# Kernel tuning notes

Hardware: AMD Instinct MI355X
Metric: run time of the kernel (lower is better)

## Reference

```python
"""Hybrid bidirectional encoder block (Hymba-style parallel head groups).

One layer: x + W_out[concat(norm(dilated-window attention heads), norm(Fourier channel groups))]
applied to RMSNorm(x); then x + ConvGLU-FFN(RMSNorm(x)); final RMSNorm.

Inputs:
  x                (BATCH, SEQ, D_MODEL)
  norm_mix_gain    (DEPTH, D_MODEL)
  w_in             (DEPTH, D_MODEL, IN_PROJ_WIDTH)   single combined projection [q | k | v | fourier]
  attn_out_gain    (DEPTH, ATTN_WIDTH)
  rel_bias_table   (N_REL_BUCKETS, N_ATTN_HEADS)      shared by all layers
  fourier_w        (DEPTH, N_FOURIER_GROUPS, FOURIER_GROUP_DIM, FOURIER_GROUP_DIM)
  fourier_b        (DEPTH, N_FOURIER_GROUPS, FOURIER_GROUP_DIM)
  fourier_out_gain (DEPTH, FOURIER_WIDTH)
  w_out            (DEPTH, MIX_WIDTH, D_MODEL)
  norm_ffn_gain    (DEPTH, D_MODEL)
  w_gate, w_val    (DEPTH, D_MODEL, D_FF)
  conv_w           (DEPTH, CONV_WIDTH, D_FF)
  conv_b           (DEPTH, D_FF)
  w_down           (DEPTH, D_FF, D_MODEL)
  final_norm_gain  (D_MODEL,)
Output: (BATCH, SEQ, D_MODEL)
"""
import math
import jax, jax.numpy as jnp
from jax import lax

D_MODEL = 1024
BATCH = 8
SEQ = 4096
DEPTH = 1

HEAD_DIM = 64
N_ATTN_HEADS = 12
ATTN_WIDTH = N_ATTN_HEADS * HEAD_DIM
N_FOURIER_GROUPS = 4
FOURIER_GROUP_DIM = 64
FOURIER_WIDTH = N_FOURIER_GROUPS * FOURIER_GROUP_DIM
MIX_WIDTH = ATTN_WIDTH + FOURIER_WIDTH
IN_PROJ_WIDTH = 3 * ATTN_WIDTH + FOURIER_WIDTH
DILATED_PATTERNS = ((128, 1), (512, 4), (2048, 16))
N_REL_BUCKETS = 32
REL_MAX_DISTANCE = 1024
D_FF = 2816
CONV_WIDTH = 3
EPS = 1e-6
NEG_INF = -1e30


def _rms_norm(x, g):
    xf = x.astype(jnp.float32)
    y = xf * lax.rsqrt(jnp.mean(xf * xf, axis=-1, keepdims=True) + EPS)
    return (y * g.astype(jnp.float32)).astype(x.dtype)


def _t5_bucket(rel):
    """T5 bidirectional relative-position bucket; rel = key_pos - query_pos (int32)."""
    nb = N_REL_BUCKETS // 2
    max_exact = nb // 2
    ret = jnp.where(rel > 0, nb, 0)
    n = jnp.abs(rel)
    nf = jnp.maximum(n, 1).astype(jnp.float32)
    large = max_exact + (jnp.log(nf / max_exact) / math.log(REL_MAX_DISTANCE / max_exact)
                         * (nb - max_exact)).astype(jnp.int32)
    large = jnp.minimum(large, nb - 1)
    return ret + jnp.where(n < max_exact, n, large)


def _dilated_branch(q, k, v, rel_table, window, dilation):
    """Centred dilated window attention. q,k,v: (B,S,H,hd) float32.
    Query s attends to s + dilation*j, j in [-half, half], half = window/(2*dilation).
    Keys are gathered by stride: the sequence is split into `dilation` residue
    subsequences, on which the pattern is a dense band handled with banded blocks.
    Returns output (B,S,H,hd) and log softmax denominator (B,S,H)."""
    B, S, H, hd = q.shape
    half = window // (2 * dilation)
    L = S // dilation
    nb = -(-L // half)
    Lp = nb * half

    def to_sub(t, extra):
        t = t.reshape(B, L, dilation, H, hd).transpose(0, 2, 1, 3, 4)
        return jnp.pad(t, ((0, 0), (0, 0), (extra, Lp - L + extra), (0, 0), (0, 0)))

    def windows(t):
        blk = to_sub(t, half).reshape(B, dilation, nb + 2, half, H, hd)
        return jnp.concatenate([blk[:, :, :-2], blk[:, :, 1:-1], blk[:, :, 2:]], axis=3)

    qb = to_sub(q, 0).reshape(B, dilation, nb, half, H, hd)
    kw, vw = windows(k), windows(v)

    qi = jnp.arange(half)
    kj = jnp.arange(3 * half)
    rel = kj[None, :] - half - qi[:, None]
    kidx = (jnp.arange(nb)[:, None] - 1) * half + kj[None, :]
    mask = (jnp.abs(rel) <= half)[None] & ((kidx >= 0) & (kidx < L))[:, None, :]
    bias = rel_table[_t5_bucket(rel * dilation)].astype(jnp.float32).transpose(2, 0, 1)

    s = jnp.einsum('brnqhd,brnkhd->brnhqk', qb, kw) * (hd ** -0.5) + bias
    s = jnp.where(mask[:, None], s, NEG_INF)
    m = jnp.max(s, axis=-1, keepdims=True)
    p = jnp.exp(s - m)
    l = jnp.sum(p, axis=-1)
    o = jnp.einsum('brnhqk,brnkhd->brnqhd', p, vw) / l.transpose(0, 1, 2, 4, 3)[..., None]
    lse = (m[..., 0] + jnp.log(l)).transpose(0, 1, 2, 4, 3)

    o = o.reshape(B, dilation, Lp, H, hd)[:, :, :L].transpose(0, 2, 1, 3, 4).reshape(B, S, H, hd)
    lse = lse.reshape(B, dilation, Lp, H)[:, :, :L].transpose(0, 2, 1, 3).reshape(B, S, H)
    return o, lse


def _dilated_attention(q, k, v, rel_table):
    """LongNet mixture of dilations: branch outputs weighted by their softmax denominators."""
    outs, lses = [], []
    for window, dilation in DILATED_PATTERNS:
        o, lse = _dilated_branch(q, k, v, rel_table, window, dilation)
        outs.append(o)
        lses.append(lse)
    w = jax.nn.softmax(jnp.stack(lses, axis=0), axis=0)
    return jnp.sum(w[..., None] * jnp.stack(outs, axis=0), axis=0)


def _fourier_mix(u, w, b):
    """FNet mixing per channel group: Re(2-D DFT over (positions, group channels)), then linear map.
    u: (B,S,G,C)."""
    f = jnp.fft.fft2(u.astype(jnp.float32), axes=(1, 3), norm="ortho").real
    return jnp.einsum('bsgc,gcd->bsgd', f, w.astype(jnp.float32)) + b.astype(jnp.float32)


def _conv_glu_ffn(h, w_gate, w_val, conv_w, conv_b, w_down):
    g = h @ w_gate
    val = h @ w_val
    pad = CONV_WIDTH // 2
    g = lax.conv_general_dilated(
        g, conv_w.astype(g.dtype)[:, None, :], window_strides=(1,), padding=((pad, pad),),
        dimension_numbers=('NWC', 'WIO', 'NWC'), feature_group_count=D_FF) + conv_b
    return (jax.nn.silu(g) * val) @ w_down


def setup_inputs(seed: int = 0) -> dict:
    key = jax.random.key(seed)
    ks = jax.random.split(key, 20)
    nrm = lambda k, shape, scale: jax.random.normal(k, shape, jnp.float32) * scale
    gain = lambda k, shape: 1.0 + 0.01 * jax.random.normal(k, shape, jnp.float32)
    return {
        "x": nrm(ks[0], (BATCH, SEQ, D_MODEL), 1.0),
        "norm_mix_gain": gain(ks[1], (DEPTH, D_MODEL)),
        "w_in": nrm(ks[2], (DEPTH, D_MODEL, IN_PROJ_WIDTH), D_MODEL ** -0.5),
        "attn_out_gain": gain(ks[3], (DEPTH, ATTN_WIDTH)),
        "rel_bias_table": nrm(ks[4], (N_REL_BUCKETS, N_ATTN_HEADS), 0.5),
        "fourier_w": nrm(ks[5], (DEPTH, N_FOURIER_GROUPS, FOURIER_GROUP_DIM, FOURIER_GROUP_DIM), FOURIER_GROUP_DIM ** -0.5),
        "fourier_b": nrm(ks[6], (DEPTH, N_FOURIER_GROUPS, FOURIER_GROUP_DIM), 0.01),
        "fourier_out_gain": gain(ks[7], (DEPTH, FOURIER_WIDTH)),
        "w_out": nrm(ks[8], (DEPTH, MIX_WIDTH, D_MODEL), MIX_WIDTH ** -0.5),
        "norm_ffn_gain": gain(ks[9], (DEPTH, D_MODEL)),
        "w_gate": nrm(ks[10], (DEPTH, D_MODEL, D_FF), D_MODEL ** -0.5),
        "w_val": nrm(ks[11], (DEPTH, D_MODEL, D_FF), D_MODEL ** -0.5),
        "conv_w": nrm(ks[12], (DEPTH, CONV_WIDTH, D_FF), CONV_WIDTH ** -0.5),
        "conv_b": nrm(ks[13], (DEPTH, D_FF), 0.01),
        "w_down": nrm(ks[14], (DEPTH, D_FF, D_MODEL), D_FF ** -0.5),
        "final_norm_gain": gain(ks[15], (D_MODEL,)),
    }


def reference(x, norm_mix_gain, w_in, attn_out_gain, rel_bias_table, fourier_w, fourier_b,
              fourier_out_gain, w_out, norm_ffn_gain, w_gate, w_val, conv_w, conv_b, w_down,
              final_norm_gain):
    B, S, _ = x.shape
    for layer in range(DEPTH):
        h = _rms_norm(x, norm_mix_gain[layer])
        proj = h @ w_in[layer]
        q = proj[..., :ATTN_WIDTH].reshape(B, S, N_ATTN_HEADS, HEAD_DIM).astype(jnp.float32)
        k = proj[..., ATTN_WIDTH:2 * ATTN_WIDTH].reshape(B, S, N_ATTN_HEADS, HEAD_DIM).astype(jnp.float32)
        v = proj[..., 2 * ATTN_WIDTH:3 * ATTN_WIDTH].reshape(B, S, N_ATTN_HEADS, HEAD_DIM).astype(jnp.float32)
        u = proj[..., 3 * ATTN_WIDTH:].reshape(B, S, N_FOURIER_GROUPS, FOURIER_GROUP_DIM)

        attn = _dilated_attention(q, k, v, rel_bias_table).reshape(B, S, ATTN_WIDTH).astype(x.dtype)
        four = _fourier_mix(u, fourier_w[layer], fourier_b[layer]).reshape(B, S, FOURIER_WIDTH).astype(x.dtype)
        mixed = jnp.concatenate([_rms_norm(attn, attn_out_gain[layer]),
                                 _rms_norm(four, fourier_out_gain[layer])], axis=-1)
        x = x + mixed @ w_out[layer]

        h = _rms_norm(x, norm_ffn_gain[layer])
        x = x + _conv_glu_ffn(h, w_gate[layer], w_val[layer], conv_w[layer], conv_b[layer], w_down[layer])
    return _rms_norm(x, final_norm_gain)
```

## Files before the change

kernel.hip:

```cpp
#include <hip/hip_runtime.h>
#include <cstdio>
#include <cstdint>

namespace pg8 {
#define PG8_LAS __attribute__((address_space(3)))
typedef unsigned short bf16_t;
typedef short bf16x8 __attribute__((ext_vector_type(8)));
typedef float f32x4 __attribute__((ext_vector_type(4)));
typedef unsigned u32x4 __attribute__((ext_vector_type(4)));
typedef int i32x4 __attribute__((ext_vector_type(4)));
template <bool I8> struct AccT { typedef f32x4 type; };
template <> struct AccT<true> { typedef i32x4 type; };
constexpr int BM = 256, BK = 64, HALF = 128, HTB = HALF * BK * 2, STAGE_BYTES = 8 * HTB, NXCD = 8, WGM = 8;

__host__ __device__ __forceinline__ int lds_byte(int r, int c) { const int st = (r >> 4) * 2 + (c >> 5), rr = r & 15, cc = c & 31, ob = rr * 64 + cc * 2; return st * 1024 + (ob ^ (((ob >> 9) & 1) << 5)); }
__host__ __device__ __forceinline__ void stage_rc(int b, int& R, int& C) { const int st = b / 1024, sb = b % 1024, swz = sb ^ (((sb >> 9) & 1) << 5); R = (st >> 1) * 16 + swz / 64; C = (st & 1) * 32 + (swz % 64) / 2; }
__host__ __device__ __forceinline__ int perm32(int rho) { const int n = rho >> 4, i = rho & 15; return 8 * (i >> 2) + 4 * n + (i & 3); }

struct Unit { int pm, pn; };
struct Gemm { const bf16_t* A; const bf16_t* Bt; int M, N, K, lda; int ovl; };
__host__ __device__ __forceinline__ int ovl_row_base(int pm) { const int b = pm / 17, k = pm - 17 * b; return b * 4096 + (k ? 254 * k - 1 : 0); }

struct StaticOrder {
    int nM, nN, nwg, G, c;
    __host__ __device__ void init(int M, int N, int G_, int c_) { nM = M / BM; nN = N / BM; nwg = nM * nN; G = G_; c = c_; }
    __host__ __device__ bool next(int i, Unit& u) const {
        const long L = (long)i * G + c; if (L >= nwg) return false;
        int wgid = (int)L; { const int q = nwg / NXCD, r = nwg % NXCD, xcd = wgid % NXCD, off = wgid / NXCD; wgid = (xcd < r ? xcd * (q + 1) : r * (q + 1) + (xcd - r) * q) + off; }
        const int nig = WGM * nN, gid = wgid / nig, fm = gid * WGM, gsz = (nM - fm) < WGM ? (nM - fm) : WGM;
        u.pm = fm + ((wgid % nig) % gsz); u.pn = (wgid % nig) / gsz; return true;
    }
    __device__ __forceinline__ void a_ready(const Unit&) const {}
    __device__ __forceinline__ void done(const Unit&) const {}
};

typedef float f32x2v_t __attribute__((ext_vector_type(2))); typedef __bf16 bf16x2v_t __attribute__((ext_vector_type(2)));
__device__ __forceinline__ unsigned cvt_pk_bf16(float lo, float hi) { f32x2v_t v = {lo, hi}; bf16x2v_t b = __builtin_convertvector(v, bf16x2v_t); return __builtin_bit_cast(unsigned, b); }

struct EpiBf16 {
    static constexpr bool PERM = true, AFTER_DRAIN = false, MIDK = false, PREFETCH = false;
    bf16_t* O; int ldc;
    __device__ __forceinline__ void operator()(const f32x4 (&acc)[2][2][4][2], const Unit& u, int wr, int wc, int fr, int fq) const {
        const int row0 = u.pm * BM + wr * 64 + fr; const int col0 = u.pn * BM + wc * 32 + 8 * fq;
#pragma unroll
        for (int ai = 0; ai < 2; ++ai)
#pragma unroll
            for (int m = 0; m < 4; ++m) { bf16_t* rowp = O + (size_t)(row0 + ai * HALF + m * 16) * ldc + col0;
#pragma unroll
                for (int bj = 0; bj < 2; ++bj) { const f32x4 v0 = acc[ai][bj][m][0], v1 = acc[ai][bj][m][1];
                    u32x4 w; w.x = cvt_pk_bf16(v0[0], v0[1]); w.y = cvt_pk_bf16(v0[2], v0[3]); w.z = cvt_pk_bf16(v1[0], v1[1]); w.w = cvt_pk_bf16(v1[2], v1[3]);
                    *(u32x4*)(rowp + bj * HALF) = w; } }
    }
};

struct EpiBf16Row {
    static constexpr bool PERM = true, AFTER_DRAIN = false, MIDK = false, PREFETCH = false;
    bf16_t* O; int ldc; const float* rs;
    __device__ __forceinline__ void operator()(const f32x4 (&acc)[2][2][4][2], const Unit& u, int wr, int wc, int fr, int fq) const {
        const int row0 = u.pm * BM + wr * 64 + fr; const int col0 = u.pn * BM + wc * 32 + 8 * fq;
#pragma unroll
        for (int ai = 0; ai < 2; ++ai)
#pragma unroll
            for (int m = 0; m < 4; ++m) { const int row = row0 + ai * HALF + m * 16; const float r = rs[row]; bf16_t* rowp = O + (size_t)row * ldc + col0;
#pragma unroll
                for (int bj = 0; bj < 2; ++bj) { const f32x4 v0 = acc[ai][bj][m][0] * r, v1 = acc[ai][bj][m][1] * r;
                    u32x4 w; w.x = cvt_pk_bf16(v0[0], v0[1]); w.y = cvt_pk_bf16(v0[2], v0[3]); w.z = cvt_pk_bf16(v1[0], v1[1]); w.w = cvt_pk_bf16(v1[2], v1[3]);
                    *(u32x4*)(rowp + bj * HALF) = w; } }
    }
};
struct EpiResF32 {
    static constexpr bool PERM = false, AFTER_DRAIN = false, MIDK = false, PREFETCH = false;
    const float* base; float* out; int ldc;
    __device__ __forceinline__ void operator()(const f32x4 (&acc)[2][2][4][2], const Unit& u, int wr, int wc, int fr, int fq) const {
        const int col0 = u.pn * BM + wc * 32 + 4 * fq;
#pragma unroll
        for (int ai = 0; ai < 2; ++ai)
#pragma unroll
            for (int m = 0; m < 4; ++m) { const int r = u.pm * BM + ai * HALF + wr * 64 + m * 16 + fr; const size_t off = (size_t)r * ldc + col0;
#pragma unroll
                for (int bj = 0; bj < 2; ++bj)
#pragma unroll
                    for (int n = 0; n < 2; ++n) { const f32x4 bs = *(const f32x4*)(base + off + bj * HALF + n * 16); *(f32x4*)(out + off + bj * HALF + n * 16) = bs + acc[ai][bj][m][n]; } }
    }
};


struct EpiX1 {
    static constexpr bool PERM = true, AFTER_DRAIN = false, MIDK = false, PREFETCH = false;
    const float* base; bf16_t* O; int ldc; float* ss;
    __device__ __forceinline__ void operator()(const f32x4 (&acc)[2][2][4][2], const Unit& u, int wr, int wc, int fr, int fq) const {
        const int row0 = u.pm * BM + wr * 64 + fr; const int col0 = u.pn * BM + wc * 32 + 8 * fq;
#pragma unroll
        for (int ai = 0; ai < 2; ++ai)
#pragma unroll
            for (int m = 0; m < 4; ++m) { const int row = row0 + ai * HALF + m * 16; const size_t off = (size_t)row * ldc + col0; float q = 0.f;
#pragma unroll
                for (int bj = 0; bj < 2; ++bj) { const f32x4 v0 = *(const f32x4*)(base + off + bj * HALF) + acc[ai][bj][m][0], v1 = *(const f32x4*)(base + off + bj * HALF + 4) + acc[ai][bj][m][1];
                    q += (v0[0] * v0[0] + v0[1] * v0[1]) + (v0[2] * v0[2] + v0[3] * v0[3]) + (v1[0] * v1[0] + v1[1] * v1[1]) + (v1[2] * v1[2] + v1[3] * v1[3]);
                    u32x4 w; w.x = cvt_pk_bf16(v0[0], v0[1]); w.y = cvt_pk_bf16(v0[2], v0[3]); w.z = cvt_pk_bf16(v1[0], v1[1]); w.w = cvt_pk_bf16(v1[2], v1[3]);
                    *(u32x4*)(O + off + bj * HALF) = w; }
                q += __shfl_xor(q, 16); q += __shfl_xor(q, 32);
                if (fq == 0) ss[(size_t)row * 16 + u.pn * 4 + wc] = q; }
    }
};
struct EpiX2 {
    static constexpr bool PERM = true, AFTER_DRAIN = false, MIDK = false, PREFETCH = false;
    bf16_t* X; int ldc; float* ss;
    __device__ __forceinline__ void operator()(const f32x4 (&acc)[2][2][4][2], const Unit& u, int wr, int wc, int fr, int fq) const {
        const int row0 = u.pm * BM + wr * 64 + fr; const int col0 = u.pn * BM + wc * 32 + 8 * fq;
#pragma unroll
        for (int ai = 0; ai < 2; ++ai)
#pragma unroll
            for (int m = 0; m < 4; ++m) { const int row = row0 + ai * HALF + m * 16; const size_t off = (size_t)row * ldc + col0; float q = 0.f;
#pragma unroll
                for (int bj = 0; bj < 2; ++bj) { const u32x4 xb = *(const u32x4*)(X + off + bj * HALF);
                    f32x4 v0, v1; v0[0] = __builtin_bit_cast(float, xb.x << 16); v0[1] = __builtin_bit_cast(float, xb.x & 0xffff0000u); v0[2] = __builtin_bit_cast(float, xb.y << 16); v0[3] = __builtin_bit_cast(float, xb.y & 0xffff0000u);
                    v1[0] = __builtin_bit_cast(float, xb.z << 16); v1[1] = __builtin_bit_cast(float, xb.z & 0xffff0000u); v1[2] = __builtin_bit_cast(float, xb.w << 16); v1[3] = __builtin_bit_cast(float, xb.w & 0xffff0000u);
                    v0 = v0 + acc[ai][bj][m][0]; v1 = v1 + acc[ai][bj][m][1];
                    q += (v0[0] * v0[0] + v0[1] * v0[1]) + (v0[2] * v0[2] + v0[3] * v0[3]) + (v1[0] * v1[0] + v1[1] * v1[1]) + (v1[2] * v1[2] + v1[3] * v1[3]);
                    u32x4 w; w.x = cvt_pk_bf16(v0[0], v0[1]); w.y = cvt_pk_bf16(v0[2], v0[3]); w.z = cvt_pk_bf16(v1[0], v1[1]); w.w = cvt_pk_bf16(v1[2], v1[3]);
                    *(u32x4*)(X + off + bj * HALF) = w; }
                q += __shfl_xor(q, 16); q += __shfl_xor(q, 32);
                if (fq == 0) ss[(size_t)row * 16 + u.pn * 4 + wc] = q; }
    }
};
struct EpiBf16Rs {
    static constexpr bool PERM = true, AFTER_DRAIN = false, MIDK = false, PREFETCH = false;
    bf16_t* O; int ldc; const float* ss; float inv_n, eps;
    __device__ __forceinline__ void operator()(const f32x4 (&acc)[2][2][4][2], const Unit& u, int wr, int wc, int fr, int fq) const {
        const int row0 = u.pm * BM + wr * 64 + fr; const int col0 = u.pn * BM + wc * 32 + 8 * fq;
#pragma unroll
        for (int ai = 0; ai < 2; ++ai)
#pragma unroll
            for (int m = 0; m < 4; ++m) { const int row = row0 + ai * HALF + m * 16; const f32x4* sp = (const f32x4*)(ss + (size_t)row * 16);
                const f32x4 s4 = (sp[0] + sp[1]) + (sp[2] + sp[3]); const float rs = 1.0f / sqrtf(((s4[0] + s4[1]) + (s4[2] + s4[3])) * inv_n + eps);
                bf16_t* rowp = O + (size_t)row * ldc + col0;
#pragma unroll
                for (int bj = 0; bj < 2; ++bj) { const f32x4 v0 = acc[ai][bj][m][0] * rs, v1 = acc[ai][bj][m][1] * rs;
                    u32x4 w; w.x = cvt_pk_bf16(v0[0], v0[1]); w.y = cvt_pk_bf16(v0[2], v0[3]); w.z = cvt_pk_bf16(v1[0], v1[1]); w.w = cvt_pk_bf16(v1[2], v1[3]);
                    *(u32x4*)(rowp + bj * HALF) = w; } }
    }
};


template <int CTRL> __device__ __forceinline__ float dppk(float keep, float x) { return __builtin_bit_cast(float, __builtin_amdgcn_update_dpp(__builtin_bit_cast(int, keep), __builtin_bit_cast(int, x), CTRL, 0xf, 0xf, false)); }
template <int CTRL> __device__ __forceinline__ float dppf(float x) { return __builtin_bit_cast(float, __builtin_amdgcn_mov_dpp(__builtin_bit_cast(int, x), CTRL, 0xf, 0xf, true)); }
struct EpiConvGlu {
    static constexpr bool PERM = true, AFTER_DRAIN = false, MIDK = false, PREFETCH = true;
    bf16_t* O; int ldc; const float* ss; const float* cw; const float* cb; PG8_LAS float* ex; int mrows; float* halo; const float* cw4;
    __device__ __forceinline__ void prefetch(const Unit& u, int wid, int lane) const {
        const int base = u.pm * BM; asm volatile("" : "+v"(lane));
        if (wid == 0) __builtin_amdgcn_global_load_lds((const unsigned*)(ss + base + lane * 4), (PG8_LAS unsigned*)(ex + 1024), 16, 0, 0);
        else if (wid < 4) __builtin_amdgcn_global_load_lds((const unsigned*)(cw4 + u.pn * 768 + (wid - 1) * 256 + lane * 4), (PG8_LAS unsigned*)(ex + 1024 + 4096 + (wid - 1) * 256), 16, 0, 0);
    }
    __device__ __forceinline__ void operator()(i32x4 (&iacc)[2][2][4][2], const Unit& u, int wr, int wc, int fr, int fq) const {
        f32x4 acc[2][2][4][2];
        const int kt = u.pm & 15, base = u.pm * BM, rend = 256;
        const int ch0 = u.pn * 128 + wc * 32 + 8 * fq;
        const bool top_open = kt != 0, bot_open = kt != 15;
        f32x4 w0[2], w1[2], w2[2], cbv[2];
        f32x4 sg[2], sv[2];
#pragma unroll
        for (int n = 0; n < 2; ++n) { const PG8_LAS float* wl = ex + 1024 + 4096 + wc * 32 + 8 * fq + 4 * n; w0[n] = *(const PG8_LAS f32x4*)wl; w1[n] = *(const PG8_LAS f32x4*)(wl + 128); w2[n] = *(const PG8_LAS f32x4*)(wl + 256); cbv[n] = *(const PG8_LAS f32x4*)(wl + 384); sg[n] = *(const PG8_LAS f32x4*)(wl + 512); sv[n] = *(const PG8_LAS f32x4*)(wl + 640); }
#pragma unroll
        for (int ai = 0; ai < 2; ++ai)
#pragma unroll
            for (int m = 0; m < 4; ++m) { const int r = ai * HALF + wr * 64 + m * 16 + fr; const float rs = ex[1024 + r];
#pragma unroll
                for (int n = 0; n < 2; ++n) { const i32x4 ig = iacc[ai][0][m][n], iv = iacc[ai][1][m][n]; const f32x4 cg = sg[n] * rs, cv = sv[n] * rs;
                    acc[ai][0][m][n] = (f32x4){(float)ig[0], (float)ig[1], (float)ig[2], (float)ig[3]} * cg; acc[ai][1][m][n] = (f32x4){(float)iv[0], (float)iv[1], (float)iv[2], (float)iv[3]} * cv; } }
        const int exi = (wc * 4 + fq) * 8;
        if (fr == 0) {
#pragma unroll
            for (int ai = 0; ai < 2; ++ai) { PG8_LAS f32x4* p = (PG8_LAS f32x4*)(ex + ((ai * 2 + wr) * 2 + 0) * 128 + exi); p[0] = acc[ai][0][0][0]; p[1] = acc[ai][0][0][1]; } }
        if (fr == 15) {
#pragma unroll
            for (int ai = 0; ai < 2; ++ai) { PG8_LAS f32x4* p = (PG8_LAS f32x4*)(ex + ((ai * 2 + wr) * 2 + 1) * 128 + exi); p[0] = acc[ai][0][3][0]; p[1] = acc[ai][0][3][1]; } }
        asm volatile("s_waitcnt lgkmcnt(0)\n\ts_barrier" ::: "memory");
#pragma unroll
        for (int ai = 0; ai < 2; ++ai) {
#pragma unroll
            for (int m = 0; m < 4; ++m) { const int r = ai * HALF + wr * 64 + m * 16 + fr; u32x4 w; unsigned wv[4]; float zz[8];
                f32x4 edge[2] = {(f32x4){0.f, 0.f, 0.f, 0.f}, (f32x4){0.f, 0.f, 0.f, 0.f}};
                if (m == 0) { const bool hz = (wr == 0 && ai == 0); const int sai = wr == 1 ? ai : 0, swr = wr == 1 ? 0 : 1; const PG8_LAS f32x4* p = (const PG8_LAS f32x4*)(ex + ((sai * 2 + swr) * 2 + 1) * 128 + exi);
                    if (!hz) { edge[0] = p[0]; edge[1] = p[1]; } }
                if (m == 3) { const bool hz = (wr == 1 && ai == 1); const int sai = wr == 0 ? ai : 1, swr = wr == 0 ? 1 : 0; const PG8_LAS f32x4* p = (const PG8_LAS f32x4*)(ex + ((sai * 2 + swr) * 2 + 0) * 128 + exi);
                    if (!hz) { edge[0] = p[0]; edge[1] = p[1]; } }
#pragma unroll
                for (int n = 0; n < 2; ++n) { float a[4];
#pragma unroll
                    for (int i = 0; i < 4; ++i) { const float gc = acc[ai][0][m][n][i];
                        const float rp = m > 0 ? dppf<0x121>(acc[ai][0][m > 0 ? m - 1 : 0][n][i]) : edge[n][i];
                        const float ln = m < 3 ? dppf<0x12F>(acc[ai][0][m < 3 ? m + 1 : 3][n][i]) : edge[n][i];
                        const float gu = dppk<0x111>(rp, gc), gd = dppk<0x101>(ln, gc);
                        const float z = __builtin_fmaf(w2[n][i], gd, __builtin_fmaf(w1[n][i], gc, __builtin_fmaf(w0[n][i], gu, cbv[n][i])));
                        if ((ai == 0 && m == 0) || (ai == 1 && m == 3)) zz[4 * n + i] = z;
                        a[i] = z * __builtin_amdgcn_rcpf(1.0f + __builtin_amdgcn_exp2f(-1.4426950408889634f * z)) * acc[ai][1][m][n][i]; }
                    wv[2 * n] = cvt_pk_bf16(a[0], a[1]); wv[2 * n + 1] = cvt_pk_bf16(a[2], a[3]); }
                w.x = wv[0]; w.y = wv[1]; w.z = wv[2]; w.w = wv[3];
                bool open = false;
                if (ai == 0 && m == 0) open = (r == 0) && top_open;
                if (ai == 1 && m == 3) open = (r == 255) && bot_open;
                if (!open) *(u32x4*)(O + (size_t)(base + r) * ldc + ch0) = w;
                if ((ai == 0 && m == 0) || (ai == 1 && m == 3)) { if (open) { float* hp = halo + ((size_t)(u.pm * 2 + (ai == 0 ? 0 : 1)) * 3) * ldc + ch0;
                        *(f32x4*)hp = acc[ai][0][m][0]; *(f32x4*)(hp + 4) = acc[ai][0][m][1];
                        *(f32x4*)(hp + ldc) = (f32x4){zz[0], zz[1], zz[2], zz[3]}; *(f32x4*)(hp + ldc + 4) = (f32x4){zz[4], zz[5], zz[6], zz[7]};
                        *(f32x4*)(hp + 2 * ldc) = acc[ai][1][m][0]; *(f32x4*)(hp + 2 * ldc + 4) = acc[ai][1][m][1]; } }
                asm volatile("" ::: "memory"); } }
        asm volatile("s_waitcnt lgkmcnt(0)\n\ts_barrier" ::: "memory");
    }
};


struct EpiX1N {
    static constexpr bool PERM = true, AFTER_DRAIN = false, MIDK = true, PREFETCH = true; static constexpr int MIDK_T = 12;
    const bf16_t* base; bf16_t* O; int ldc; float* ss; const float* sa; PG8_LAS float* st;
    __device__ __forceinline__ void prefetch(const Unit& u, int wid, int lane) const {
        asm volatile("" : "+v"(lane));
#pragma unroll
        for (int i = 0; i < 2; ++i) { const int piece = wid * 2 + i;
            __builtin_amdgcn_global_load_lds((const unsigned*)(sa + (size_t)u.pm * BM * 16 + piece * 256 + lane * 4), (PG8_LAS unsigned*)(st + piece * 256), 16, 0, 0); }
    }
    __device__ __forceinline__ void row_stats(int rl, int fq, float& ra, float& rf) const {
        const f32x4 s4 = *(const PG8_LAS f32x4*)(st + rl * 16 + 4 * fq); float a = fq < 3 ? (s4[0] + s4[1]) + (s4[2] + s4[3]) : 0.f, f = fq == 3 ? s4[0] : 0.f;
        a += __shfl_xor(a, 16); a += __shfl_xor(a, 32); f += __shfl_xor(f, 16); f += __shfl_xor(f, 32);
        ra = __builtin_amdgcn_rsqf(a * (1.0f / 768.0f) + 1e-6f); rf = __builtin_amdgcn_rsqf(f * (1.0f / 256.0f) + 1e-6f);
    }
    __device__ __forceinline__ void midk(f32x4 (&acc)[2][2][4][2], const Unit& u, int wr, int fr, int fq) const {
#pragma unroll
        for (int ai = 0; ai < 2; ++ai)
#pragma unroll
            for (int m = 0; m < 4; ++m) { float ra, rf; row_stats(ai * HALF + wr * 64 + m * 16 + fr, fq, ra, rf); const float ratio = ra * __builtin_amdgcn_rcpf(rf);
#pragma unroll
                for (int bj = 0; bj < 2; ++bj) { acc[ai][bj][m][0] = acc[ai][bj][m][0] * ratio; acc[ai][bj][m][1] = acc[ai][bj][m][1] * ratio; } }
    }
    __device__ __forceinline__ void operator()(const f32x4 (&acc)[2][2][4][2], const Unit& u, int wr, int wc, int fr, int fq) const {
        const int row0 = u.pm * BM + wr * 64 + fr; const int col0 = u.pn * BM + wc * 32 + 8 * fq;
#pragma unroll
        for (int ai = 0; ai < 2; ++ai)
#pragma unroll
            for (int m = 0; m < 4; ++m) { const int row = row0 + ai * HALF + m * 16; const size_t off = (size_t)row * ldc + col0; float ra, rf; row_stats(row - u.pm * BM, fq, ra, rf);
#pragma unroll
                for (int bj = 0; bj < 2; ++bj) { const u32x4 xb = *(const u32x4*)(base + off + bj * HALF); f32x4 v0, v1;
                    v0[0] = __builtin_bit_cast(float, xb.x << 16); v0[1] = __builtin_bit_cast(float, xb.x & 0xffff0000u); v0[2] = __builtin_bit_cast(float, xb.y << 16); v0[3] = __builtin_bit_cast(float, xb.y & 0xffff0000u);
                    v1[0] = __builtin_bit_cast(float, xb.z << 16); v1[1] = __builtin_bit_cast(float, xb.z & 0xffff0000u); v1[2] = __builtin_bit_cast(float, xb.w << 16); v1[3] = __builtin_bit_cast(float, xb.w & 0xffff0000u);
                    v0 = v0 + acc[ai][bj][m][0] * rf; v1 = v1 + acc[ai][bj][m][1] * rf;
                    u32x4 w; w.x = cvt_pk_bf16(v0[0], v0[1]); w.y = cvt_pk_bf16(v0[2], v0[3]); w.z = cvt_pk_bf16(v1[0], v1[1]); w.w = cvt_pk_bf16(v1[2], v1[3]);
                    *(u32x4*)(O + off + bj * HALF) = w; }
                }
        asm volatile("s_waitcnt lgkmcnt(0)\n\ts_barrier" ::: "memory");
    }
};


struct EpiFinal {
    static constexpr bool PERM = true, AFTER_DRAIN = false, MIDK = false, PREFETCH = false;
    const bf16_t* X1; float* out; int ldc; const float* gain; float* xbuf; unsigned* cnt; PG8_LAS unsigned char* lx;
    __device__ __forceinline__ void operator()(f32x4 (&acc)[2][2][4][2], const Unit& u, int wr, int wc, int fr, int fq) const {
        PG8_LAS float* P = (PG8_LAS float*)lx; PG8_LAS float* S = (PG8_LAS float*)(lx + 4096);
        int tid = (wr * 4 + wc) * 64 + fq * 16 + fr; asm volatile("" : "+v"(tid)); const int col0 = u.pn * BM + wc * 32 + 8 * fq;
#pragma unroll
        for (int ai = 0; ai < 2; ++ai)
#pragma unroll
            for (int m = 0; m < 4; ++m) { const int rl = ai * HALF + wr * 64 + m * 16 + fr; const size_t off = (size_t)(u.pm * BM + rl) * ldc + col0; float q = 0.f;
#pragma unroll
                for (int bj = 0; bj < 2; ++bj) { const u32x4 xb = *(const u32x4*)(X1 + off + bj * HALF); f32x4 v0, v1;
                    v0[0] = __builtin_bit_cast(float, xb.x << 16); v0[1] = __builtin_bit_cast(float, xb.x & 0xffff0000u); v0[2] = __builtin_bit_cast(float, xb.y << 16); v0[3] = __builtin_bit_cast(float, xb.y & 0xffff0000u);
                    v1[0] = __builtin_bit_cast(float, xb.z << 16); v1[1] = __builtin_bit_cast(float, xb.z & 0xffff0000u); v1[2] = __builtin_bit_cast(float, xb.w << 16); v1[3] = __builtin_bit_cast(float, xb.w & 0xffff0000u);
                    v0 = v0 + acc[ai][bj][m][0]; v1 = v1 + acc[ai][bj][m][1]; acc[ai][bj][m][0] = v0; acc[ai][bj][m][1] = v1;
                    q += ((v0[0] * v0[0] + v0[1] * v0[1]) + (v0[2] * v0[2] + v0[3] * v0[3])) + ((v1[0] * v1[0] + v1[1] * v1[1]) + (v1[2] * v1[2] + v1[3] * v1[3])); }
                q += __shfl_xor(q, 16); q += __shfl_xor(q, 32);
                if (fq == 0) P[rl * 4 + wc] = q; }
        asm volatile("s_waitcnt lgkmcnt(0)\n\ts_barrier" ::: "memory");
        if (tid < 256) { const float s = (P[tid * 4] + P[tid * 4 + 1]) + (P[tid * 4 + 2] + P[tid * 4 + 3]);
            __hip_atomic_store(xbuf + ((size_t)(u.pm * BM + tid) * 4 + u.pn), s, __ATOMIC_RELAXED, __HIP_MEMORY_SCOPE_AGENT);
            asm volatile("s_waitcnt vmcnt(0)" ::: "memory");
            if ((tid & 63) == 0) __hip_atomic_fetch_add(cnt + 64 * u.pm, 1u, __ATOMIC_RELAXED, __HIP_MEMORY_SCOPE_AGENT); }
        if (tid < 64) { unsigned spins = 0;
            while ((unsigned)__builtin_amdgcn_readfirstlane(__hip_atomic_load(cnt + 64 * u.pm, __ATOMIC_RELAXED, __HIP_MEMORY_SCOPE_AGENT)) < 16u) { __builtin_amdgcn_s_sleep(2); if (++spins > 400000u) break; }
            __builtin_amdgcn_fence(__ATOMIC_ACQUIRE, "agent"); }
        asm volatile("s_waitcnt vmcnt(0) lgkmcnt(0)\n\ts_barrier" ::: "memory");
        if (tid < 256) { const float* xp = xbuf + (size_t)(u.pm * BM + tid) * 4; float t = 0.f;
#pragma unroll
            for (int k = 0; k < 4; ++k) t += __hip_atomic_load(xp + k, __ATOMIC_RELAXED, __HIP_MEMORY_SCOPE_AGENT);
            S[tid] = 1.0f / sqrtf(t * (1.0f / 1024.0f) + 1e-6f); }
        asm volatile("s_waitcnt vmcnt(0) lgkmcnt(0)\n\ts_barrier" ::: "memory");
        f32x4 gv[2][2];
#pragma unroll
        for (int bj = 0; bj < 2; ++bj)
#pragma unroll
            for (int n = 0; n < 2; ++n) gv[bj][n] = *(const f32x4*)(gain + col0 + bj * HALF + n * 4);
#pragma unroll
        for (int ai = 0; ai < 2; ++ai)
#pragma unroll
            for (int m = 0; m < 4; ++m) { const int rl = ai * HALF + wr * 64 + m * 16 + fr; const float rs = S[rl]; const size_t off = (size_t)(u.pm * BM + rl) * ldc + col0;
#pragma unroll
                for (int bj = 0; bj < 2; ++bj)
#pragma unroll
                    for (int n = 0; n < 2; ++n) *(f32x4*)(out + off + bj * HALF + n * 4) = acc[ai][bj][m][n] * rs * gv[bj][n]; }
    }
};

template <bool I8> __device__ __forceinline__ typename AccT<I8>::type mma16(bf16x8 a, bf16x8 b, typename AccT<I8>::type c) {
    if constexpr (I8) return __builtin_amdgcn_mfma_i32_16x16x64_i8(__builtin_bit_cast(i32x4, a), __builtin_bit_cast(i32x4, b), c, 0, 0, 0);
    else return __builtin_amdgcn_mfma_f32_16x16x32_bf16(a, b, c, 0, 0, 0);
}
template <class Epi, class Sched, bool ALIGN_EPI = false, bool SP2 = false, bool I8 = false>
__device__ __forceinline__ void gemm_phase(PG8_LAS unsigned char* lds, const Gemm g, const Sched& S, const Epi& E) {
    int tid = threadIdx.x; asm volatile("" : "+v"(tid));
    const int wid = __builtin_amdgcn_readfirstlane(tid >> 6), lane = tid & 63, wr = wid >> 2, wc = wid & 3, fr = lane & 15, fq = lane >> 4;
    const int K = g.K, nt = K / BK, lda = g.lda;
    unsigned voffA[2], voffB[2];
#pragma unroll
    for (int i = 0; i < 2; ++i) { int R, C; stage_rc(tid * 16 + i * 8192, R, C); const int Rb = Epi::PERM ? ((R & ~31) + perm32(R & 31)) : R;
        voffA[i] = (unsigned)(R * lda + C) * 2u; voffB[i] = (unsigned)(Rb * K + C) * 2u; }
    const size_t kstep = (size_t)(BK * 2);
    const size_t hstepA = (size_t)HALF * lda * 2, hstepB = (size_t)HALF * K * 2;
    const size_t tstepA = 2 * hstepA, tstepB = 2 * hstepB;
    const unsigned ldsw = (unsigned)wid * 1024u;
    const int aoff = lds_byte(wr * 64 + fr, fq * 8), boff = lds_byte(wc * 32 + fr, fq * 8);
#define PG8_SA(b, h) (((b) * 2 + (h)) * HTB)
#define PG8_SB(b, h) ((4 + (b) * 2 + (h)) * HTB)
#define PG8_STAGE(bufoff, gbase, voff) do { _Pragma("unroll") for (int _i = 0; _i < 2; ++_i) \
        __builtin_amdgcn_global_load_lds((const unsigned*)((const char*)(gbase) + (voff)[_i]), (PG8_LAS unsigned*)(lds + (bufoff) + ldsw + _i * 8192), 16, 0, 0); } while (0)
#define PG8_LDA(dst, b, h) do { _Pragma("unroll") for (int m = 0; m < 4; ++m) _Pragma("unroll") for (int k = 0; k < 2; ++k) dst[m][k] = *(const PG8_LAS bf16x8*)(lds + PG8_SA(b, h) + aoff + m * 2048 + k * 1024); } while (0)
#define PG8_LDB(dst, b, h) do { _Pragma("unroll") for (int n = 0; n < 2; ++n) _Pragma("unroll") for (int k = 0; k < 2; ++k) dst[n][k] = *(const PG8_LAS bf16x8*)(lds + PG8_SB(b, h) + boff + n * 2048 + k * 1024); } while (0)
#define PG8_MMA(ai, bj, At, Bt) do { __builtin_amdgcn_s_setprio(1); _Pragma("unroll") for (int m = 0; m < 4; ++m) _Pragma("unroll") for (int n = 0; n < 2; ++n) _Pragma("unroll") for (int k = 0; k < 2; ++k) \
        acc[ai][bj][m][n] = mma16<I8>(Bt[n][k], At[m][k], acc[ai][bj][m][n]); __builtin_amdgcn_s_setprio(0); } while (0)
#define PG8_WAIT_V(n) asm volatile("s_waitcnt vmcnt(" #n ")" ::: "memory")
#define PG8_WAIT_L(n) asm volatile("s_waitcnt lgkmcnt(" #n ")" ::: "memory")
#define PG8_BAR __builtin_amdgcn_s_barrier()
#define PG8_SCHED __builtin_amdgcn_sched_barrier(0)
    Unit cur, nxt; int ui = 0;
    if (!S.next(0, cur)) return;
    typedef typename AccT<I8>::type acc_t; acc_t acc[2][2][4][2];
#pragma unroll
    for (int a = 0; a < 2; ++a)
#pragma unroll
        for (int b = 0; b < 2; ++b)
#pragma unroll
            for (int m = 0; m < 4; ++m)
#pragma unroll
                for (int n = 0; n < 2; ++n) acc[a][b][m][n] = (acc_t){0, 0, 0, 0};
    bf16x8 At[4][2], B0[2][2], B1[2][2];
    const char* cA = (const char*)g.A + (g.ovl ? (size_t)ovl_row_base(cur.pm) * lda * 2 : (size_t)cur.pm * tstepA); const char* cB = (const char*)g.Bt + (size_t)cur.pn * tstepB;
    S.a_ready(cur);
    if constexpr (Epi::PREFETCH) E.prefetch(cur, wid, lane);
    if constexpr (SP2) {
        PG8_STAGE(PG8_SB(0, 0), cB, voffB); PG8_STAGE(PG8_SB(0, 1), cB + hstepB, voffB); PG8_STAGE(PG8_SA(0, 0), cA, voffA); PG8_STAGE(PG8_SA(0, 1), cA + hstepA, voffA);
        if (wr == 1) PG8_BAR;
        PG8_WAIT_V(2); PG8_BAR;
        PG8_STAGE(PG8_SB(1, 0), cB + kstep, voffB); PG8_STAGE(PG8_SA(1, 0), cA + kstep, voffA); PG8_STAGE(PG8_SB(1, 1), cB + hstepB + kstep, voffB);
        PG8_WAIT_V(6); PG8_BAR;
    } else {
        PG8_STAGE(PG8_SB(0, 0), cB, voffB); PG8_STAGE(PG8_SA(0, 0), cA, voffA); PG8_STAGE(PG8_SB(0, 1), cB + hstepB, voffB); PG8_STAGE(PG8_SA(0, 1), cA + hstepA, voffA);
        if (wr == 1) PG8_BAR;
        PG8_WAIT_V(4); PG8_BAR;
        PG8_STAGE(PG8_SB(1, 0), cB + kstep, voffB); PG8_STAGE(PG8_SA(1, 0), cA + kstep, voffA); PG8_STAGE(PG8_SB(1, 1), cB + hstepB + kstep, voffB);
        PG8_WAIT_V(6); PG8_BAR;
    }
    for (;;) {
        const bool has_next = S.next(ui + 1, nxt);
        const char* nA = has_next ? (const char*)g.A + (g.ovl ? (size_t)ovl_row_base(nxt.pm) * lda * 2 : (size_t)nxt.pm * tstepA) : cA; const char* nB = has_next ? (const char*)g.Bt + (size_t)nxt.pn * tstepB : cB;
        for (int t = 0; t < nt; t += 2) {
            const bool last = (t == nt - 2);
            const char* a1 = cA + (size_t)(t + 1) * kstep;
            const char* a2 = last ? nA : cA + (size_t)(t + 2) * kstep; const char* b2 = last ? nB : cB + (size_t)(t + 2) * kstep;
            const char* a3 = a2 + kstep; const char* b3 = b2 + kstep;
            if (last && has_next) S.a_ready(nxt);
            if constexpr (Epi::MIDK) { if (t == Epi::MIDK_T) E.midk(acc, cur, wr, fr, fq); }
            if constexpr (SP2) {
            PG8_LDB(B0, 0, 0); PG8_LDB(B1, 0, 1); PG8_SCHED; PG8_LDA(At, 0, 0); PG8_STAGE(PG8_SA(1, 1), a1 + hstepA, voffA);
            PG8_WAIT_V(8); PG8_WAIT_L(0); PG8_BAR; PG8_MMA(0, 0, At, B0); PG8_MMA(0, 1, At, B1); PG8_BAR; PG8_SCHED;
            PG8_LDA(At, 0, 1); PG8_STAGE(PG8_SB(0, 0), b2, voffB); PG8_STAGE(PG8_SB(0, 1), b2 + hstepB, voffB); PG8_STAGE(PG8_SA(0, 0), a2, voffA);
            PG8_WAIT_V(8); PG8_WAIT_L(0); PG8_BAR; PG8_MMA(1, 0, At, B0); PG8_MMA(1, 1, At, B1); PG8_BAR; PG8_SCHED;
            PG8_LDB(B0, 1, 0); PG8_LDB(B1, 1, 1); PG8_SCHED; PG8_LDA(At, 1, 0); PG8_STAGE(PG8_SA(0, 1), a2 + hstepA, voffA);
            PG8_WAIT_V(8); PG8_WAIT_L(0); PG8_BAR; PG8_MMA(0, 0, At, B0); PG8_MMA(0, 1, At, B1); PG8_BAR; PG8_SCHED;
            PG8_LDA(At, 1, 1); PG8_STAGE(PG8_SB(1, 0), b3, voffB); PG8_STAGE(PG8_SB(1, 1), b3 + hstepB, voffB); PG8_STAGE(PG8_SA(1, 0), a3, voffA);
            PG8_WAIT_V(8); PG8_WAIT_L(0); PG8_BAR; PG8_MMA(1, 0, At, B0); PG8_MMA(1, 1, At, B1); PG8_BAR; PG8_SCHED;
            } else {
            PG8_LDB(B0, 0, 0); PG8_SCHED; PG8_LDA(At, 0, 0); PG8_STAGE(PG8_SA(1, 1), a1 + hstepA, voffA);
            PG8_WAIT_L(8); PG8_BAR; PG8_WAIT_L(0); PG8_MMA(0, 0, At, B0); PG8_BAR; PG8_SCHED;
            PG8_LDB(B1, 0, 1); PG8_STAGE(PG8_SB(0, 0), b2, voffB);
            PG8_BAR; PG8_WAIT_L(0); PG8_MMA(0, 1, At, B1); PG8_BAR;
            PG8_LDA(At, 0, 1); PG8_STAGE(PG8_SA(0, 0), a2, voffA);
            PG8_BAR; PG8_WAIT_L(0); PG8_MMA(1, 0, At, B0); PG8_BAR; PG8_SCHED;
            PG8_STAGE(PG8_SB(0, 1), b2 + hstepB, voffB);
            PG8_WAIT_V(6); PG8_BAR; PG8_MMA(1, 1, At, B1); PG8_BAR;
            PG8_LDB(B0, 1, 0); PG8_SCHED; PG8_LDA(At, 1, 0); PG8_STAGE(PG8_SA(0, 1), a2 + hstepA, voffA);
            PG8_WAIT_L(8); PG8_BAR; PG8_WAIT_L(0); PG8_MMA(0, 0, At, B0); PG8_BAR; PG8_SCHED;
            PG8_LDB(B1, 1, 1); PG8_STAGE(PG8_SB(1, 0), b3, voffB);
            PG8_BAR; PG8_WAIT_L(0); PG8_MMA(0, 1, At, B1); PG8_BAR;
            PG8_LDA(At, 1, 1); PG8_STAGE(PG8_SA(1, 0), a3, voffA);
            PG8_BAR; PG8_WAIT_L(0); PG8_MMA(1, 0, At, B0); PG8_BAR; PG8_SCHED;
            PG8_STAGE(PG8_SB(1, 1), b3 + hstepB, voffB);
            PG8_WAIT_V(6); PG8_BAR; PG8_MMA(1, 1, At, B1); PG8_BAR;
            }
        }
        if constexpr (ALIGN_EPI) { if (wr == 0) PG8_BAR; }
        if constexpr (!Epi::AFTER_DRAIN) { E(acc, cur, wr, wc, fr, fq); S.done(cur); }
        if constexpr (Epi::PREFETCH) { if (has_next) E.prefetch(nxt, wid, lane); }
        if (!has_next) break;
#pragma unroll
        for (int a = 0; a < 2; ++a)
#pragma unroll
            for (int b = 0; b < 2; ++b)
#pragma unroll
                for (int m = 0; m < 4; ++m)
#pragma unroll
                    for (int n = 0; n < 2; ++n) acc[a][b][m][n] = (acc_t){0, 0, 0, 0};
        cur = nxt; cA = nA; cB = nB; ++ui;
        if constexpr (ALIGN_EPI) { if (wr == 1) PG8_BAR; }
    }
    PG8_WAIT_V(0);
    if constexpr (!ALIGN_EPI) { if (wr == 0) PG8_BAR; }
    PG8_BAR;
#undef PG8_SA
#undef PG8_SB
#undef PG8_STAGE
#undef PG8_LDA
#undef PG8_LDB
#undef PG8_MMA
#undef PG8_WAIT_V
#undef PG8_WAIT_L
#undef PG8_BAR
#undef PG8_SCHED
}
}

constexpr int NWAVES = 8;
#ifndef MK_ONE_LAUNCH
#define MK_ONE_LAUNCH 1
#endif
constexpr int N_PHASES = 11;

constexpr int BATCH = 8, SEQ = 4096, D = 1024, NH = 12, HD = 64, AW = 768, NG = 4, GD = 64, FW = 256, MIXW = 1024, NPROJ = 2560, FF = 2816;
constexpr int M = BATCH * SEQ;
constexpr float EPS = 1e-6f;

constexpr size_t MiB = 1u << 20;
constexpr size_t WS_CTL = 0, CTL_ZERO_BYTES = 96 * 1024;
constexpr size_t WS_TAB = 1 * MiB;
constexpr size_t TAB_BIAS = 0;
constexpr size_t TAB_MG = 32 * 1024;
constexpr size_t TAB_TW = 192 * 1024;
constexpr size_t TAB_CW4 = 256 * 1024;
constexpr size_t WS_WIN = 2 * MiB;
constexpr size_t WS_WOUT = 7 * MiB;
constexpr size_t WS_WGV = 9 * MiB;
constexpr size_t WS_WD = 20 * MiB;
constexpr size_t WS_XN = 26 * MiB;
constexpr size_t WS_PROJ = 90 * MiB;
constexpr size_t WS_A2 = 250 * MiB;
constexpr size_t WS_PQ = 314 * MiB;
constexpr size_t WS_ML = 380 * MiB;
constexpr size_t WS_A8 = 314 * MiB;
constexpr size_t WS_HALO = 400 * MiB;
constexpr size_t WS_RS0 = 441 * MiB;
constexpr size_t WS_XBUF = 440 * MiB;
constexpr size_t WS_SSA = 446 * MiB;
constexpr size_t WS_SS1 = 442 * MiB;
constexpr size_t WS_SS2 = 444 * MiB;
constexpr size_t WS_GV = 90 * MiB;
constexpr size_t WS_END = 448 * MiB;
constexpr int CW_BAR = 1024, CW_PANEL = 8192, CW_CMAX = 16384;

constexpr int RING_OFF = 0, RING_BYTES = 131072;
constexpr int LDSCTL_OFF = RING_BYTES, MISC_OFF = LDSCTL_OFF + 320;
// ... 645 lines not shown
```

Before: 942.8 us.

## Permute A rows in ConvGLU GEMM so each lane owns consecutive rows for the conv

Permutes the A-operand row loading for the ConvGLU epilogue GEMM so each lane's four m-fragments hold four consecutive sequence rows. The 3-tap depthwise conv can then use register values for interior neighbours and needs only two DPP shifts per element instead of four cross-lane moves. The gate scale is also folded into the conv weights, and the row scales are read as one vector load. This adds permutation arithmetic to the load addresses and changes store patterns to row-strided writes, which may reduce coalescing.

```diff
diff --git a/kernel.hip b/kernel.hip
--- a/kernel.hip
+++ b/kernel.hip
@@ -146,7 +146,7 @@
 template <int CTRL> __device__ __forceinline__ float dppk(float keep, float x) { return __builtin_bit_cast(float, __builtin_amdgcn_update_dpp(__builtin_bit_cast(int, keep), __builtin_bit_cast(int, x), CTRL, 0xf, 0xf, false)); }
 template <int CTRL> __device__ __forceinline__ float dppf(float x) { return __builtin_bit_cast(float, __builtin_amdgcn_mov_dpp(__builtin_bit_cast(int, x), CTRL, 0xf, 0xf, true)); }
 struct EpiConvGlu {
-    static constexpr bool PERM = true, AFTER_DRAIN = false, MIDK = false, PREFETCH = true;
+    static constexpr bool PERM = true, AFTER_DRAIN = false, MIDK = false, PREFETCH = true, PERMA = true;
     bf16_t* O; int ldc; const float* ss; const float* cw; const float* cb; PG8_LAS float* ex; int mrows; float* halo; const float* cw4;
     __device__ __forceinline__ void prefetch(const Unit& u, int wid, int lane) const {
         const int base = u.pm * BM; asm volatile("" : "+v"(lane));
@@ -155,20 +155,20 @@
     }
     __device__ __forceinline__ void operator()(i32x4 (&iacc)[2][2][4][2], const Unit& u, int wr, int wc, int fr, int fq) const {
         f32x4 acc[2][2][4][2];
-        const int kt = u.pm & 15, base = u.pm * BM, rend = 256;
+        const int kt = u.pm & 15, base = u.pm * BM;
         const int ch0 = u.pn * 128 + wc * 32 + 8 * fq;
         const bool top_open = kt != 0, bot_open = kt != 15;
-        f32x4 w0[2], w1[2], w2[2], cbv[2];
-        f32x4 sg[2], sv[2];
-#pragma unroll
-        for (int n = 0; n < 2; ++n) { const PG8_LAS float* wl = ex + 1024 + 4096 + wc * 32 + 8 * fq + 4 * n; w0[n] = *(const PG8_LAS f32x4*)wl; w1[n] = *(const PG8_LAS f32x4*)(wl + 128); w2[n] = *(const PG8_LAS f32x4*)(wl + 256); cbv[n] = *(const PG8_LAS f32x4*)(wl + 384); sg[n] = *(const PG8_LAS f32x4*)(wl + 512); sv[n] = *(const PG8_LAS f32x4*)(wl + 640); }
-#pragma unroll
-        for (int ai = 0; ai < 2; ++ai)
-#pragma unroll
-            for (int m = 0; m < 4; ++m) { const int r = ai * HALF + wr * 64 + m * 16 + fr; const float rs = ex[1024 + r];
-#pragma unroll
-                for (int n = 0; n < 2; ++n) { const i32x4 ig = iacc[ai][0][m][n], iv = iacc[ai][1][m][n]; const f32x4 cg = sg[n] * rs, cv = sv[n] * rs;
-                    acc[ai][0][m][n] = (f32x4){(float)ig[0], (float)ig[1], (float)ig[2], (float)ig[3]} * cg; acc[ai][1][m][n] = (f32x4){(float)iv[0], (float)iv[1], (float)iv[2], (float)iv[3]} * cv; } }
+        f32x4 w0[2], w1[2], w2[2], cbv[2], sv[2];
+#pragma unroll
+        for (int n = 0; n < 2; ++n) { const PG8_LAS float* wl = ex + 1024 + 4096 + wc * 32 + 8 * fq + 4 * n; const f32x4 sg = *(const PG8_LAS f32x4*)(wl + 512);
+            w0[n] = *(const PG8_LAS f32x4*)wl * sg; w1[n] = *(const PG8_LAS f32x4*)(wl + 128) * sg; w2[n] = *(const PG8_LAS f32x4*)(wl + 256) * sg; cbv[n] = *(const PG8_LAS f32x4*)(wl + 384); sv[n] = *(const PG8_LAS f32x4*)(wl + 640); }
+#pragma unroll
+        for (int ai = 0; ai < 2; ++ai) { const f32x4 rs4 = *(const PG8_LAS f32x4*)(ex + 1024 + ai * HALF + wr * 64 + fr * 4);
+#pragma unroll
+            for (int m = 0; m < 4; ++m) { const float rs = rs4[m];
+#pragma unroll
+                for (int n = 0; n < 2; ++n) { const i32x4 ig = iacc[ai][0][m][n], iv = iacc[ai][1][m][n]; const f32x4 cv = sv[n] * rs;
+                    acc[ai][0][m][n] = (f32x4){(float)ig[0], (float)ig[1], (float)ig[2], (float)ig[3]} * rs; acc[ai][1][m][n] = (f32x4){(float)iv[0], (float)iv[1], (float)iv[2], (float)iv[3]} * cv; } } }
         const int exi = (wc * 4 + fq) * 8;
         if (fr == 0) {
 #pragma unroll
@@ -179,31 +179,36 @@
         asm volatile("s_waitcnt lgkmcnt(0)\n\ts_barrier" ::: "memory");
 #pragma unroll
         for (int ai = 0; ai < 2; ++ai) {
-#pragma unroll
-            for (int m = 0; m < 4; ++m) { const int r = ai * HALF + wr * 64 + m * 16 + fr; u32x4 w; unsigned wv[4]; float zz[8];
-                f32x4 edge[2] = {(f32x4){0.f, 0.f, 0.f, 0.f}, (f32x4){0.f, 0.f, 0.f, 0.f}};
-                if (m == 0) { const bool hz = (wr == 0 && ai == 0); const int sai = wr == 1 ? ai : 0, swr = wr == 1 ? 0 : 1; const PG8_LAS f32x4* p = (const PG8_LAS f32x4*)(ex + ((sai * 2 + swr) * 2 + 1) * 128 + exi);
-                    if (!hz) { edge[0] = p[0]; edge[1] = p[1]; } }
-                if (m == 3) { const bool hz = (wr == 1 && ai == 1); const int sai = wr == 0 ? ai : 1, swr = wr == 0 ? 1 : 0; const PG8_LAS f32x4* p = (const PG8_LAS f32x4*)(ex + ((sai * 2 + swr) * 2 + 0) * 128 + exi);
-                    if (!hz) { edge[0] = p[0]; edge[1] = p[1]; } }
-#pragma unroll
-                for (int n = 0; n < 2; ++n) { float a[4];
-#pragma unroll
-                    for (int i = 0; i < 4; ++i) { const float gc = acc[ai][0][m][n][i];
-                        const float rp = m > 0 ? dppf<0x121>(acc[ai][0][m > 0 ? m - 1 : 0][n][i]) : edge[n][i];
-                        const float ln = m < 3 ? dppf<0x12F>(acc[ai][0][m < 3 ? m + 1 : 3][n][i]) : edge[n][i];
-                        const float gu = dppk<0x111>(rp, gc), gd = dppk<0x101>(ln, gc);
-                        const float z = __builtin_fmaf(w2[n][i], gd, __builtin_fmaf(w1[n][i], gc, __builtin_fmaf(w0[n][i], gu, cbv[n][i])));
-                        if ((ai == 0 && m == 0) || (ai == 1 && m == 3)) zz[4 * n + i] = z;
-                        a[i] = z * __builtin_amdgcn_rcpf(1.0f + __builtin_amdgcn_exp2f(-1.4426950408889634f * z)) * acc[ai][1][m][n][i]; }
-                    wv[2 * n] = cvt_pk_bf16(a[0], a[1]); wv[2 * n + 1] = cvt_pk_bf16(a[2], a[3]); }
-                w.x = wv[0]; w.y = wv[1]; w.z = wv[2]; w.w = wv[3];
+            f32x4 et[2] = {(f32x4){0.f, 0.f, 0.f, 0.f}, (f32x4){0.f, 0.f, 0.f, 0.f}}, eb[2] = {(f32x4){0.f, 0.f, 0.f, 0.f}, (f32x4){0.f, 0.f, 0.f, 0.f}};
+            { const bool hz = (wr == 0 && ai == 0); const int sai = wr == 1 ? ai : 0, swr = wr == 1 ? 0 : 1; const PG8_LAS f32x4* p = (const PG8_LAS f32x4*)(ex + ((sai * 2 + swr) * 2 + 1) * 128 + exi);
+              if (!hz) { et[0] = p[0]; et[1] = p[1]; } }
+            { const bool hz = (wr == 1 && ai == 1); const int sai = wr == 0 ? ai : 1, swr = wr == 0 ? 1 : 0; const PG8_LAS f32x4* p = (const PG8_LAS f32x4*)(ex + ((sai * 2 + swr) * 2 + 0) * 128 + exi);
+              if (!hz) { eb[0] = p[0]; eb[1] = p[1]; } }
+            float a[4][8], zz[8];
+#pragma unroll
+            for (int n = 0; n < 2; ++n)
+#pragma unroll
+                for (int i = 0; i < 4; ++i) { const float g0 = acc[ai][0][0][n][i], g1 = acc[ai][0][1][n][i], g2 = acc[ai][0][2][n][i], g3 = acc[ai][0][3][n][i];
+                    const float up = dppk<0x111>(et[n][i], g3), dn = dppk<0x101>(eb[n][i], g0);
+                    const float c0 = w0[n][i], c1 = w1[n][i], c2 = w2[n][i], cb0 = cbv[n][i];
+                    float z[4];
+                    z[0] = __builtin_fmaf(c2, g1, __builtin_fmaf(c1, g0, __builtin_fmaf(c0, up, cb0)));
+                    z[1] = __builtin_fmaf(c2, g2, __builtin_fmaf(c1, g1, __builtin_fmaf(c0, g0, cb0)));
+                    z[2] = __builtin_fmaf(c2, g3, __builtin_fmaf(c1, g2, __builtin_fmaf(c0, g1, cb0)));
+                    z[3] = __builtin_fmaf(c2, dn, __builtin_fmaf(c1, g3, __builtin_fmaf(c0, g2, cb0)));
+                    zz[4 * n + i] = ai == 0 ? z[0] : z[3];
+#pragma unroll
+                    for (int m = 0; m < 4; ++m) a[m][4 * n + i] = z[m] * __builtin_amdgcn_rcpf(1.0f + __builtin_amdgcn_exp2f(-1.4426950408889634f * z[m])) * acc[ai][1][m][n][i]; }
+#pragma unroll
+            for (int m = 0; m < 4; ++m) { const int r = ai * HALF + wr * 64 + fr * 4 + m; u32x4 w;
+                w.x = cvt_pk_bf16(a[m][0], a[m][1]); w.y = cvt_pk_bf16(a[m][2], a[m][3]); w.z = cvt_pk_bf16(a[m][4], a[m][5]); w.w = cvt_pk_bf16(a[m][6], a[m][7]);
                 bool open = false;
                 if (ai == 0 && m == 0) open = (r == 0) && top_open;
                 if (ai == 1 && m == 3) open = (r == 255) && bot_open;
                 if (!open) *(u32x4*)(O + (size_t)(base + r) * ldc + ch0) = w;
                 if ((ai == 0 && m == 0) || (ai == 1 && m == 3)) { if (open) { float* hp = halo + ((size_t)(u.pm * 2 + (ai == 0 ? 0 : 1)) * 3) * ldc + ch0;
-                        *(f32x4*)hp = acc[ai][0][m][0]; *(f32x4*)(hp + 4) = acc[ai][0][m][1];
+                        const PG8_LAS float* sl = ex + 1024 + 4096 + 512 + wc * 32 + 8 * fq;
+                        *(f32x4*)hp = acc[ai][0][m][0] * *(const PG8_LAS f32x4*)sl; *(f32x4*)(hp + 4) = acc[ai][0][m][1] * *(const PG8_LAS f32x4*)(sl + 4);
                         *(f32x4*)(hp + ldc) = (f32x4){zz[0], zz[1], zz[2], zz[3]}; *(f32x4*)(hp + ldc + 4) = (f32x4){zz[4], zz[5], zz[6], zz[7]};
                         *(f32x4*)(hp + 2 * ldc) = acc[ai][1][m][0]; *(f32x4*)(hp + 2 * ldc + 4) = acc[ai][1][m][1]; } }
                 asm volatile("" ::: "memory"); } }
@@ -301,6 +306,8 @@
     }
 };
 
+template <class E, class = void> struct HasPermA { static constexpr bool v = false; };
+template <class E> struct HasPermA<E, decltype((void)E::PERMA)> { static constexpr bool v = E::PERMA; };
 template <bool I8> __device__ __forceinline__ typename AccT<I8>::type mma16(bf16x8 a, bf16x8 b, typename AccT<I8>::type c) {
     if constexpr (I8) return __builtin_amdgcn_mfma_i32_16x16x64_i8(__builtin_bit_cast(i32x4, a), __builtin_bit_cast(i32x4, b), c, 0, 0, 0);
     else return __builtin_amdgcn_mfma_f32_16x16x32_bf16(a, b, c, 0, 0, 0);
@@ -313,7 +320,8 @@
     unsigned voffA[2], voffB[2];
 #pragma unroll
     for (int i = 0; i < 2; ++i) { int R, C; stage_rc(tid * 16 + i * 8192, R, C); const int Rb = Epi::PERM ? ((R & ~31) + perm32(R & 31)) : R;
-        voffA[i] = (unsigned)(R * lda + C) * 2u; voffB[i] = (unsigned)(Rb * K + C) * 2u; }
+        const int Ra = HasPermA<Epi>::v ? ((R & ~63) + (R & 15) * 4 + ((R >> 4) & 3)) : R;
+        voffA[i] = (unsigned)(Ra * lda + C) * 2u; voffB[i] = (unsigned)(Rb * K + C) * 2u; }
     const size_t kstep = (size_t)(BK * 2);
     const size_t hstepA = (size_t)HALF * lda * 2, hstepB = (size_t)HALF * K * 2;
     const size_t tstepA = 2 * hstepA, tstepB = 2 * hstepB;
```

After: 940.5 us. Within noise of the previous version (-0.2%).
